# Optimization experiments

Measured on AMD Instinct MI355X. Metric: run time of the kernel, lower is better.

Reference implementation:

```python
"""Hybrid decoder block (1 layer): parallel head groups (Hymba-style) combining
(A) sliding-window grouped-query attention with learned per-head sinks and partial rotary, and
(B) a chunked causal gMLP spatial-gating unit, sharing ONE input projection and ONE output projection,
followed by a dense SwiGLU FFN. Post-norm with DeepNorm residual scaling.

Inputs:
  x          (BATCH, SEQ, D_MODEL) float32 residual stream (post-embedding)
  positions  (BATCH, SEQ) int32 token positions (used by rotary)
  parameters: see setup_inputs(); per-layer tensors carry a leading DEPTH axis.
Output:
  (BATCH, SEQ, D_MODEL)
"""
import jax, jax.numpy as jnp
from jax import lax

D_MODEL = 1024
BATCH = 8
SEQ = 4096
DEPTH = 1

MIX_WIDTH = D_MODEL
ATTN_WIDTH = MIX_WIDTH // 2
SGU_WIDTH = MIX_WIDTH - ATTN_WIDTH
HEAD_DIM = 64
N_Q_HEADS = ATTN_WIDTH // HEAD_DIM
N_KV_HEADS = 2
Q_PER_KV = N_Q_HEADS // N_KV_HEADS
KV_WIDTH = N_KV_HEADS * HEAD_DIM
WINDOW = 128
BLOCK = 128
ROPE_THETA = 500000.0
ROT_DIM = HEAD_DIM // 4
SGU_CHUNK = 128
N_SGU_GROUPS = 4
SGU_GROUP_DIM = SGU_WIDTH // N_SGU_GROUPS
D_FF = -(-8 * D_MODEL // (3 * 256)) * 256
IN_WIDTH = ATTN_WIDTH + 2 * KV_WIDTH + 2 * SGU_WIDTH
LN_EPS = 1e-5
ALPHA = (2.0 * DEPTH) ** 0.25
BETA = (8.0 * DEPTH) ** -0.25


def layer_norm(x, g, b):
    x32 = x.astype(jnp.float32)
    mu = jnp.mean(x32, axis=-1, keepdims=True)
    var = jnp.mean(jnp.square(x32 - mu), axis=-1, keepdims=True)
    y = (x32 - mu) * lax.rsqrt(var + LN_EPS) * g.astype(jnp.float32) + b.astype(jnp.float32)
    return y.astype(x.dtype)


def rope_tables(positions):
    inv_freq = ROPE_THETA ** (-jnp.arange(0, ROT_DIM, 2, dtype=jnp.float32) / ROT_DIM)
    ang = positions.astype(jnp.float32)[..., None] * inv_freq
    return jnp.cos(ang)[:, :, None, :], jnp.sin(ang)[:, :, None, :]


def apply_partial_rope(t, cos, sin):
    half = ROT_DIM // 2
    t1 = t[..., :half].astype(jnp.float32)
    t2 = t[..., half:ROT_DIM].astype(jnp.float32)
    rot = jnp.concatenate([t1 * cos - t2 * sin, t2 * cos + t1 * sin], axis=-1).astype(t.dtype)
    return jnp.concatenate([rot, t[..., ROT_DIM:]], axis=-1)


def sliding_window_attention(q, k, v, sinks):
    b, s = q.shape[0], q.shape[1]
    nb = s // BLOCK
    qb = q.reshape(b, nb, BLOCK, N_KV_HEADS, Q_PER_KV, HEAD_DIM)

    def band(t):
        cur = t.reshape(b, nb, BLOCK, N_KV_HEADS, HEAD_DIM)
        prev = jnp.pad(cur, ((0, 0), (1, 0), (0, 0), (0, 0), (0, 0)))[:, :-1]
        return jnp.concatenate([prev, cur], axis=2)

    kb, vb = band(k), band(v)
    scores = jnp.einsum('bnqkgd,bnskd->bnkgqs', qb, kb).astype(jnp.float32) * (HEAD_DIM ** -0.5)
    qi = jnp.arange(BLOCK)[:, None]
    kj = jnp.arange(2 * BLOCK)[None, :]
    rel = qi + BLOCK - kj
    kpos = jnp.arange(nb)[:, None, None] * BLOCK + kj - BLOCK
    allowed = (rel >= 0) & (rel < WINDOW) & (kpos >= 0)
    scores = jnp.where(allowed[None, :, None, None, :, :], scores, -1e30)
    sink = jnp.broadcast_to(
        sinks.astype(jnp.float32).reshape(N_KV_HEADS, Q_PER_KV)[None, None, :, :, None, None],
        scores.shape[:-1] + (1,))
    probs = jax.nn.softmax(jnp.concatenate([scores, sink], axis=-1), axis=-1)[..., :-1]
    out = jnp.einsum('bnkgqs,bnskd->bnqkgd', probs.astype(v.dtype), vb)
    return out.reshape(b, s, ATTN_WIDTH)


def spatial_gating(su, sv, ln_g, ln_b, w_s, b_s):
    b, s = su.shape[0], su.shape[1]
    nc = s // SGU_CHUNK
    u = jax.nn.gelu(su, approximate=False)
    vv = layer_norm(jax.nn.gelu(sv, approximate=False), ln_g, ln_b)
    vv = vv.reshape(b, nc, SGU_CHUNK, N_SGU_GROUPS, SGU_GROUP_DIM)
    causal = jnp.tril(jnp.ones((SGU_CHUNK, SGU_CHUNK), dtype=w_s.dtype))
    mixed = jnp.einsum('hts,bcshd->bcthd', w_s * causal, vv) + b_s.T[:, :, None]
    return u * mixed.reshape(b, s, SGU_WIDTH)


def swiglu(h, w_gate, w_up, w_down):
    return (jax.nn.silu(h @ w_gate) * (h @ w_up)) @ w_down


def setup_inputs(seed: int = 0) -> dict:
    key = jax.random.key(seed)
    ks = jax.random.split(key, 24)
    f32 = jnp.float32
    L = DEPTH

    def nrm(k, shape, scale):
        return jax.random.normal(k, shape, f32) * scale

    x = jax.random.normal(ks[0], (BATCH, SEQ, D_MODEL), f32)
    positions = jnp.broadcast_to(jnp.arange(SEQ, dtype=jnp.int32)[None, :], (BATCH, SEQ))
    col_scale = jnp.concatenate([
        jnp.ones((ATTN_WIDTH + KV_WIDTH,), f32),
        jnp.full((KV_WIDTH,), BETA, f32),
        jnp.full((2 * SGU_WIDTH,), BETA, f32)])
    w_in = nrm(ks[1], (L, D_MODEL, IN_WIDTH), D_MODEL ** -0.5) * col_scale
    return {
        "x": x,
        "positions": positions,
        "ln_in_g": 1.0 + nrm(ks[2], (D_MODEL,), 0.02),
        "ln_in_b": nrm(ks[3], (D_MODEL,), 0.02),
        "w_in": w_in,
        "b_in": nrm(ks[4], (L, IN_WIDTH), 0.02),
        "attn_sinks": nrm(ks[5], (L, N_Q_HEADS), 0.5),
        "sgu_ln_g": 1.0 + nrm(ks[6], (L, SGU_WIDTH), 0.02),
        "sgu_ln_b": nrm(ks[7], (L, SGU_WIDTH), 0.02),
        "sgu_w": nrm(ks[8], (L, N_SGU_GROUPS, SGU_CHUNK, SGU_CHUNK), 0.5 * SGU_CHUNK ** -0.5),
        "sgu_b": 1.0 + nrm(ks[9], (L, N_SGU_GROUPS, SGU_CHUNK), 0.1),
        "w_out": nrm(ks[10], (L, MIX_WIDTH, D_MODEL), BETA * MIX_WIDTH ** -0.5),
        "b_out": nrm(ks[11], (L, D_MODEL), 0.02),
        "ln_mix_g": 1.0 + nrm(ks[12], (L, D_MODEL), 0.02),
        "ln_mix_b": nrm(ks[13], (L, D_MODEL), 0.02),
        "w_gate": nrm(ks[14], (L, D_MODEL, D_FF), BETA * D_MODEL ** -0.5),
        "w_up": nrm(ks[15], (L, D_MODEL, D_FF), BETA * D_MODEL ** -0.5),
        "w_down": nrm(ks[16], (L, D_FF, D_MODEL), BETA * D_FF ** -0.5),
        "ln_ffn_g": 1.0 + nrm(ks[17], (L, D_MODEL), 0.02),
        "ln_ffn_b": nrm(ks[18], (L, D_MODEL), 0.02),
    }


def reference(x, positions, ln_in_g, ln_in_b, w_in, b_in, attn_sinks, sgu_ln_g, sgu_ln_b,
              sgu_w, sgu_b, w_out, b_out, ln_mix_g, ln_mix_b, w_gate, w_up, w_down,
              ln_ffn_g, ln_ffn_b):
    b, s, _ = x.shape
    cos, sin = rope_tables(positions)
    h = layer_norm(x, ln_in_g, ln_in_b)
    splits = [ATTN_WIDTH, ATTN_WIDTH + KV_WIDTH, ATTN_WIDTH + 2 * KV_WIDTH,
              ATTN_WIDTH + 2 * KV_WIDTH + SGU_WIDTH]
    for l in range(DEPTH):
        proj = h @ w_in[l] + b_in[l]
        q, k, v, su, sv = jnp.split(proj, splits, axis=-1)
        q = apply_partial_rope(q.reshape(b, s, N_Q_HEADS, HEAD_DIM), cos, sin)
        k = apply_partial_rope(k.reshape(b, s, N_KV_HEADS, HEAD_DIM), cos, sin)
        v = v.reshape(b, s, N_KV_HEADS, HEAD_DIM)
        attn = sliding_window_attention(q, k, v, attn_sinks[l])
        sgu = spatial_gating(su, sv, sgu_ln_g[l], sgu_ln_b[l], sgu_w[l], sgu_b[l])
        mix = jnp.concatenate([attn, sgu], axis=-1) @ w_out[l] + b_out[l]
        h = layer_norm(ALPHA * h + mix, ln_mix_g[l], ln_mix_b[l])
        ffn = swiglu(h, w_gate[l], w_up[l], w_down[l])
        h = layer_norm(ALPHA * h + ffn, ln_ffn_g[l], ln_ffn_b[l])
    return h
```

## Files before the change

### kernel.hip

```cpp
#include <hip/hip_runtime.h>
#include <hip/hip_cooperative_groups.h>
#include <cstdio>
#include <cstdint>
namespace cg = cooperative_groups;
namespace pg8 {
#define PG8_LAS __attribute__((address_space(3)))
typedef unsigned short bf16_t;
typedef short bf16x8 __attribute__((ext_vector_type(8)));
typedef float f32x4 __attribute__((ext_vector_type(4)));
typedef unsigned u32x4 __attribute__((ext_vector_type(4)));
constexpr int BM = 256, BK = 64, HALF = 128, HTB = HALF * BK * 2  , STAGE_BYTES = 8 * HTB, NXCD = 8, WGM = 8;

__host__ __device__ __forceinline__ int lds_byte(int r, int c) { const int st = (r >> 4) * 2 + (c >> 5), rr = r & 15, cc = c & 31, ob = rr * 64 + cc * 2; return st * 1024 + (ob ^ (((ob >> 9) & 1) << 5)); }
__host__ __device__ __forceinline__ void stage_rc(int b, int& R, int& C) { const int st = b / 1024, sb = b % 1024, swz = sb ^ (((sb >> 9) & 1) << 5); R = (st >> 1) * 16 + swz / 64; C = (st & 1) * 32 + (swz % 64) / 2; }
__host__ __device__ __forceinline__ int perm32(int rho) { const int n = rho >> 4, i = rho & 15; return 8 * (i >> 2) + 4 * n + (i & 3); }

struct Unit { int pm, pn; };
struct Gemm { const bf16_t* A; const bf16_t* Bt; int M, N, K; };

struct StaticOrder {
    int nM, nN, nwg, G, c;
    __host__ __device__ void init(int M, int N, int G_, int c_) { nM = M / BM; nN = N / BM; nwg = nM * nN; G = G_; c = c_; }
    __host__ __device__ bool next(int i, Unit& u) const {
        const long L = (long)i * G + c; if (L >= nwg) return false;
// ... 385 lines not shown

template <int MODE, int R>
__device__ __forceinline__ void ln_rows(Frame& F, const float* src, const float* g, const float* b, bf16* ob, float* st, float* of) {
    const int gw = F.bx * NWAVES + F.wave, NGW = F.G * NWAVES;
    f32x4 gv[4], bv[4];
#pragma unroll
    for (int j = 0; j < 4; ++j) { gv[j] = *((const f32x4*)g + F.lane + 64 * j); bv[j] = *((const f32x4*)b + F.lane + 64 * j); }
    for (int m0 = gw * R; m0 < M; m0 += NGW * R) {
        f32x4 v[R][4]; float s[R], q[R];
#pragma unroll
        for (int r = 0; r < R; ++r) { const f32x4* xr = (const f32x4*)(src + (size_t)(m0 + r) * D) + F.lane;
#pragma unroll
            for (int j = 0; j < 4; ++j) v[r][j] = __builtin_nontemporal_load(xr + 64 * j); }
#pragma unroll
        for (int r = 0; r < R; ++r) { s[r] = 0.f;
#pragma unroll
            for (int j = 0; j < 4; ++j) s[r] += (v[r][j].x + v[r][j].y) + (v[r][j].z + v[r][j].w); }
#pragma unroll
        for (int r = 0; r < R; ++r) s[r] = wave_sum_u(s[r]);
#pragma unroll
        for (int r = 0; r < R; ++r) { s[r] *= (1.f / D); q[r] = 0.f;
#pragma unroll
            for (int j = 0; j < 4; ++j) { v[r][j] = v[r][j] - s[r]; q[r] += (v[r][j].x * v[r][j].x + v[r][j].y * v[r][j].y) + (v[r][j].z * v[r][j].z + v[r][j].w * v[r][j].w); } }
#pragma unroll
        for (int r = 0; r < R; ++r) q[r] = wave_sum_u(q[r]);
#pragma unroll
        for (int r = 0; r < R; ++r) {
            const float rstd = 1.f / sqrtf(q[r] * (1.f / D) + LN_EPS); const int m = m0 + r;
            if (MODE == 0) {
                v2u* o8 = (v2u*)(ob + (size_t)m * D) + F.lane;
#pragma unroll
                for (int j = 0; j < 4; ++j) { const f32x4 y = v[r][j] * rstd * gv[j] + bv[j]; v2u w; w.x = pk2(y.x, y.y); w.y = pk2(y.z, y.w); o8[64 * j] = w; }
                if (F.lane == 0) { st[2 * m] = s[r]; st[2 * m + 1] = rstd; }
            } else {
                f32x4* o = (f32x4*)(of + (size_t)m * D) + F.lane;
#pragma unroll
                for (int j = 0; j < 4; ++j) o[64 * j] = v[r][j] * rstd * gv[j] + bv[j];
            }
        }
    }
}

template <int NP, int R>
__device__ __forceinline__ void chain_rows(Frame& F, const bf16* mix, const bf16* ffn, bf16* ob, float* of) {
    const int gw = F.bx * NWAVES + F.wave, NGW = F.G * NWAVES;
    int ln = F.lane; asm volatile("" : "+v"(ln));
    for (int m0 = gw * R; m0 < M; m0 += NGW * R) {
        f32x4 v[R][4]; v2u mw[R][4], fw[R][4]; float s[R], q[R];
#pragma unroll
        for (int r = 0; r < R; ++r) { const f32x4* xr = (const f32x4*)(F.x + (size_t)(m0 + r) * D) + ln; const v2u* mr = (const v2u*)(mix + (size_t)(m0 + r) * D) + ln;
#pragma unroll
            for (int j = 0; j < 4; ++j) { v[r][j] = __builtin_nontemporal_load(xr + 64 * j); mw[r][j] = __builtin_nontemporal_load(mr + 64 * j); }
        }
#pragma unroll
        for (int pass = 0; pass < NP; ++pass) {
            if (NP == 3 && pass == 1) {
#pragma unroll
                for (int r = 0; r < R; ++r) { const v2u* fr_ = (const v2u*)(ffn + (size_t)(m0 + r) * D) + ln;
#pragma unroll
                    for (int j = 0; j < 4; ++j) fw[r][j] = __builtin_nontemporal_load(fr_ + 64 * j); } }
#pragma unroll
            for (int r = 0; r < R; ++r) { s[r] = 0.f;
#pragma unroll
                for (int j = 0; j < 4; ++j) s[r] += (v[r][j].x + v[r][j].y) + (v[r][j].z + v[r][j].w); }
#pragma unroll
            for (int r = 0; r < R; ++r) s[r] = wave_sum_u(s[r]);
#pragma unroll
            for (int r = 0; r < R; ++r) { s[r] *= (1.f / D); q[r] = 0.f;
#pragma unroll
                for (int j = 0; j < 4; ++j) { v[r][j] = v[r][j] - s[r]; q[r] += (v[r][j].x * v[r][j].x + v[r][j].y * v[r][j].y) + (v[r][j].z * v[r][j].z + v[r][j].w * v[r][j].w); } }
#pragma unroll
            for (int r = 0; r < R; ++r) q[r] = wave_sum_u(q[r]);
            float rstd[R];
#pragma unroll
            for (int r = 0; r < R; ++r) rstd[r] = 1.f / sqrtf(q[r] * (1.f / D) + LN_EPS);
            asm volatile("" ::: "memory");
            const float* gp = pass == 0 ? F.ln_in_g : (pass == 1 ? F.ln_mix_g : F.ln_ffn_g); const float* bp = pass == 0 ? F.ln_in_b : (pass == 1 ? F.ln_mix_b : F.ln_ffn_b);
#pragma unroll
            for (int j = 0; j < 4; ++j) { const f32x4 gv = *((const f32x4*)gp + ln + 64 * j), bv = *((const f32x4*)bp + ln + 64 * j);
#pragma unroll
                for (int r = 0; r < R; ++r) {
                    const f32x4 y = v[r][j] * rstd[r] * gv + bv;
                    if (pass == 0) { const f32x4 a = (f32x4){bflo(mw[r][j].x), bfhi(mw[r][j].x), bflo(mw[r][j].y), bfhi(mw[r][j].y)}; v[r][j] = y * ALPHA + a; }
                    else if (pass == 1 && NP == 2) { v2u w; w.x = pk2(y.x, y.y); w.y = pk2(y.z, y.w); *((v2u*)(ob + (size_t)(m0 + r) * D) + ln + 64 * j) = w; }
                    else if (pass == 1) { const f32x4 a = (f32x4){bflo(fw[r][j].x), bfhi(fw[r][j].x), bflo(fw[r][j].y), bfhi(fw[r][j].y)}; v[r][j] = y * ALPHA + a; }
                    else __builtin_nontemporal_store(y, (f32x4*)(of + (size_t)(m0 + r) * D) + ln + 64 * j); } }
        }
    }
}

template <int NP, int R>
__device__ __forceinline__ void cr_load(const float* x, const bf16* mix, const bf16* ffn, int m0, int ln, f32x4 (&v)[R][4], v2u (&mw)[R][4], v2u (&fw)[R][4]) {
#pragma unroll
    for (int r = 0; r < R; ++r) { const f32x4* xr = (const f32x4*)(x + (size_t)(m0 + r) * D) + ln; const v2u* mr = (const v2u*)(mix + (size_t)(m0 + r) * D) + ln;
#pragma unroll
        for (int j = 0; j < 4; ++j) { v[r][j] = __builtin_nontemporal_load(xr + 64 * j); mw[r][j] = __builtin_nontemporal_load(mr + 64 * j); }
        if (NP == 3) { const v2u* fr_ = (const v2u*)(ffn + (size_t)(m0 + r) * D) + ln;
#pragma unroll
            for (int j = 0; j < 4; ++j) fw[r][j] = __builtin_nontemporal_load(fr_ + 64 * j); } }
}
template <int NP, int R>
__device__ __forceinline__ void cr_process(const LAS float* GBL, int m0, int ln, f32x4 (&v)[R][4], v2u (&mw)[R][4], v2u (&fw)[R][4], bf16* ob, float* of) {
    float s[R], q[R], rstd[R];
#pragma unroll
    for (int pass = 0; pass < NP; ++pass) {
#pragma unroll
        for (int r = 0; r < R; ++r) { s[r] = 0.f;
#pragma unroll
            for (int j = 0; j < 4; ++j) s[r] += (v[r][j].x + v[r][j].y) + (v[r][j].z + v[r][j].w); }
#pragma unroll
        for (int r = 0; r < R; ++r) s[r] = wave_sum_u(s[r]);
#pragma unroll
        for (int r = 0; r < R; ++r) { s[r] *= (1.f / D); q[r] = 0.f;
#pragma unroll
            for (int j = 0; j < 4; ++j) { v[r][j] = v[r][j] - s[r]; q[r] += (v[r][j].x * v[r][j].x + v[r][j].y * v[r][j].y) + (v[r][j].z * v[r][j].z + v[r][j].w * v[r][j].w); } }
#pragma unroll
        for (int r = 0; r < R; ++r) q[r] = wave_sum_u(q[r]);
#pragma unroll
        for (int r = 0; r < R; ++r) rstd[r] = 1.f / sqrtf(q[r] * (1.f / D) + LN_EPS);
#pragma unroll
        for (int j = 0; j < 4; ++j) { const f32x4 gv = *(const LAS f32x4*)(GBL + (2 * pass) * 1024 + ln * 4 + 256 * j), bv = *(const LAS f32x4*)(GBL + (2 * pass + 1) * 1024 + ln * 4 + 256 * j);
#pragma unroll
            for (int r = 0; r < R; ++r) {
                const f32x4 y = v[r][j] * rstd[r] * gv + bv;
                if (pass == 0) { const f32x4 a = (f32x4){bflo(mw[r][j].x), bfhi(mw[r][j].x), bflo(mw[r][j].y), bfhi(mw[r][j].y)}; v[r][j] = y * ALPHA + a; }
                else if (pass == 1 && NP == 2) { v2u w; w.x = pk2(y.x, y.y); w.y = pk2(y.z, y.w); *((v2u*)(ob + (size_t)(m0 + r) * D) + ln + 64 * j) = w; }
                else if (pass == 1) { const f32x4 a = (f32x4){bflo(fw[r][j].x), bfhi(fw[r][j].x), bflo(fw[r][j].y), bfhi(fw[r][j].y)}; v[r][j] = y * ALPHA + a; }
                else __builtin_nontemporal_store(y, (f32x4*)(of + (size_t)(m0 + r) * D) + ln + 64 * j); } }
    }
}
template <int NP, int R>
__device__ __forceinline__ void chain_rows2(Frame& F, const bf16* mix, const bf16* ffn, bf16* ob, float* of) {
    LAS float* GBL = (LAS float*)F.lds;
    for (int i = F.tid; i < 1024; i += NWAVES * 64) { GBL[i] = F.ln_in_g[i]; GBL[1024 + i] = F.ln_in_b[i]; GBL[2048 + i] = F.ln_mix_g[i]; GBL[3072 + i] = F.ln_mix_b[i];
        if (NP == 3) { GBL[4096 + i] = F.ln_ffn_g[i]; GBL[5120 + i] = F.ln_ffn_b[i]; } }
    __syncthreads();
    int ln = F.lane; asm volatile("" : "+v"(ln));
    const int step = F.G * NWAVES * R; int m0 = (F.bx * NWAVES + F.wave) * R;
    f32x4 va[R][4], vb[R][4]; v2u ma[R][4], mb[R][4], fa[R][4], fb[R][4];
    if (m0 < M) cr_load<NP, R>(F.x, mix, ffn, m0, ln, va, ma, fa);
    while (m0 < M) {
        asm volatile("" : "+v"(ln));
        int m1 = m0 + step; if (m1 < M) cr_load<NP, R>(F.x, mix, ffn, m1, ln, vb, mb, fb);
        cr_process<NP, R>(GBL, m0, ln, va, ma, fa, ob, of);
        m0 = m1; if (m0 >= M) break;
        asm volatile("" : "+v"(ln));
        m1 = m0 + step; if (m1 < M) cr_load<NP, R>(F.x, mix, ffn, m1, ln, va, ma, fa);
        cr_process<NP, R>(GBL, m0, ln, vb, mb, fb, ob, of);
        m0 = m1;
    }
    __syncthreads();
}

template <int R>
__device__ __forceinline__ void l0_process(const LAS float* GBL, int m0, int ln, f32x4 (&v)[R][4], bf16* ob, float* st) {
    float s[R], q[R], rstd[R];
#pragma unroll
    for (int r = 0; r < R; ++r) { s[r] = 0.f;
#pragma unroll
        for (int j = 0; j < 4; ++j) s[r] += (v[r][j].x + v[r][j].y) + (v[r][j].z + v[r][j].w); }
#pragma unroll
    for (int r = 0; r < R; ++r) s[r] = wave_sum_u(s[r]);
#pragma unroll
    for (int r = 0; r < R; ++r) { s[r] *= (1.f / D); q[r] = 0.f;
#pragma unroll
        for (int j = 0; j < 4; ++j) { v[r][j] = v[r][j] - s[r]; q[r] += (v[r][j].x * v[r][j].x + v[r][j].y * v[r][j].y) + (v[r][j].z * v[r][j].z + v[r][j].w * v[r][j].w); } }
#pragma unroll
    for (int r = 0; r < R; ++r) q[r] = wave_sum_u(q[r]);
#pragma unroll
    for (int r = 0; r < R; ++r) rstd[r] = 1.f / sqrtf(q[r] * (1.f / D) + LN_EPS);
#pragma unroll
    for (int j = 0; j < 4; ++j) { const f32x4 gv = *(const LAS f32x4*)(GBL + ln * 4 + 256 * j), bv = *(const LAS f32x4*)(GBL + 1024 + ln * 4 + 256 * j);
#pragma unroll
        for (int r = 0; r < R; ++r) { const f32x4 y = v[r][j] * rstd[r] * gv + bv; v2u w; w.x = pk2(y.x, y.y); w.y = pk2(y.z, y.w); *((v2u*)(ob + (size_t)(m0 + r) * D) + ln + 64 * j) = w; } }
    if (ln == 0) {
#pragma unroll
        for (int r = 0; r < R; ++r) { st[2 * (m0 + r)] = s[r]; st[2 * (m0 + r) + 1] = rstd[r]; } }
}
template <int R>
__device__ __forceinline__ void l0_load(const float* src, int m0, int ln, f32x4 (&v)[R][4]) {
#pragma unroll
    for (int r = 0; r < R; ++r) { const f32x4* xr = (const f32x4*)(src + (size_t)(m0 + r) * D) + ln;
#pragma unroll
        for (int j = 0; j < 4; ++j) v[r][j] = __builtin_nontemporal_load(xr + 64 * j); }
}
template <int R>
__device__ __forceinline__ void ln_rows2(Frame& F, const float* src, const float* g, const float* b, bf16* ob, float* st) {
    LAS float* GBL = (LAS float*)F.lds;
    __syncthreads();
    for (int i = F.tid; i < 1024; i += NWAVES * 64) { GBL[i] = g[i]; GBL[1024 + i] = b[i]; }
    __syncthreads();
    int ln = F.lane; asm volatile("" : "+v"(ln));
    const int step = F.G * NWAVES * R; int m0 = (F.bx * NWAVES + F.wave) * R;
    f32x4 va[R][4], vb[R][4];
    if (m0 < M) l0_load<R>(src, m0, ln, va);
    while (m0 < M) {
        asm volatile("" : "+v"(ln));
        int m1 = m0 + step; if (m1 < M) l0_load<R>(src, m1, ln, vb);
        l0_process<R>(GBL, m0, ln, va, ob, st);
        m0 = m1; if (m0 >= M) break;
        asm volatile("" : "+v"(ln));
        m1 = m0 + step; if (m1 < M) l0_load<R>(src, m1, ln, va);
        l0_process<R>(GBL, m0, ln, vb, ob, st);
        m0 = m1;
    }
    __syncthreads();
}

constexpr int I_IN = (D / 64) * (NIN / 32), I_O = (D / 64) * (D / 32), I_G = (D / 64) * (DFF / 32), I_D = (DFF / 64) * (D / 32);
constexpr int NITEMS = I_IN + I_O + 2 * I_G + I_D;
constexpr int NWG1 = (M / 256) * (NIN / 256);
__device__ __forceinline__ void transpose_dispatch(Frame& F, int it, LAS float* scr) {
    int r = it;
    if (r < I_IN) { p0_transpose_item(F.w_in, D, NIN, F.WinT, 0, scr, r, F.lane); return; } r -= I_IN;
    if (r < I_O) { p0_transpose_item(F.w_out, D, D, F.WoT, 0, scr, r, F.lane); return; } r -= I_O;
    if (r < I_G) { p0_transpose_item(F.w_gate, D, DFF, F.WguT, 1, scr, r, F.lane); return; } r -= I_G;
    if (r < I_G) { p0_transpose_item(F.w_up, D, DFF, F.WguT, 2, scr, r, F.lane); return; } r -= I_G;
    p0_transpose_item(F.w_down, DFF, D, F.WdT, 0, scr, r, F.lane);
}
__device__ __forceinline__ void p1_tail_transposes(Frame& F) {
    const int rem = NWG1 % F.G;
    if (rem == 0 || F.bx < rem) return;
    LAS float* scr = (LAS float*)(F.lds + F.wave * 16384);
    const int tw = (F.bx - rem) * NWAVES + F.wave, NTW = (F.G - rem) * NWAVES;
    for (int it = I_IN + tw; it < NITEMS; it += NTW) transpose_dispatch(F, it, scr);
}
__device__ __forceinline__ void p0_prologue(Frame& F) {
    LAS float* scr = (LAS float*)(F.lds + F.wave * 16384);
    const int gw = F.bx * NWAVES + F.wave, NGW = F.G * NWAVES;
    const int nit0 = (NWG1 % F.G == 0) ? NITEMS : I_IN;
    for (int it = gw; it < nit0; it += NGW) transpose_dispatch(F, it, scr);
    const int gt = F.bx * (NWAVES * 64) + F.tid, NGT = F.G * NWAVES * 64;
    for (int i = gt; i < 4 * 128 * 128 / 2; i += NGT) { const int e = 2 * i, t = (e >> 7) & 127, s = e & 127; const float a = F.sgu_w[e], b = F.sgu_w[e + 1];
        ((unsigned*)F.Wsb)[i] = pk2(s <= t ? a : 0.f, (s + 1) <= t ? b : 0.f); }
    for (int i = gt; i < M * 8; i += NGT) { const int row = i >> 3, k = i & 7;
        const float invf[8] = {1.0f, 0.1939227432012558f, 0.03760603070259094f, 0.007292664609849453f, 0.0014142135623842478f, 0.00027424818836152554f, 5.3182957344688475e-05f, 1.0313385246263351e-05f};
        float fv = invf[0];
#pragma unroll
        for (int q = 1; q < 8; ++q) fv = (k == q) ? invf[q] : fv;
        const float ang = (float)F.pos[row] * fv;
        double rev = (double)ang * 0.15915494309189535; rev -= __builtin_rint(rev);
        const float fr2 = 2.0f * (float)rev;
        typedef _Float16 h16x2 __attribute__((ext_vector_type(2)));
        h16x2 cs; cs.x = (_Float16)cospif(fr2); cs.y = (_Float16)sinpif(fr2);
        F.ROPE[(size_t)row * 8 + k] = __builtin_bit_cast(unsigned, cs); }
    ln_rows2<4>(F, F.x, F.ln_in_g, F.ln_in_b, F.XN, F.ST0);
}

#define MFMA16(a, b, c) __builtin_amdgcn_mfma_f32_16x16x32_bf16((a), (b), (c), 0, 0, 0)
constexpr int KS_LD = 72, VT_LD = 264;
constexpr int ATT_K_OFF = 0, ATT_V_OFF = 256 * KS_LD * 2;
__device__ __forceinline__ float h_lo(unsigned w) { return (float)__builtin_bit_cast(_Float16, (unsigned short)(w & 0xffffu)); }
__device__ __forceinline__ float h_hi(unsigned w) { return (float)__builtin_bit_cast(_Float16, (unsigned short)(w >> 16)); }
__device__ __forceinline__ v4u rope8(v4u w, v4u pw, v4u t0, v4u t1, float sg) {
    const unsigned tw[8] = {t0.x, t0.y, t0.z, t0.w, t1.x, t1.y, t1.z, t1.w};
    const unsigned ww[4] = {w.x, w.y, w.z, w.w}, pp[4] = {pw.x, pw.y, pw.z, pw.w};
    unsigned o[4];
#pragma unroll
    for (int e = 0; e < 4; ++e) {
        const float ra = bflo(ww[e]) * h_lo(tw[2 * e]) + sg * (bflo(pp[e]) * h_hi(tw[2 * e]));
        const float rb = bfhi(ww[e]) * h_lo(tw[2 * e + 1]) + sg * (bfhi(pp[e]) * h_hi(tw[2 * e + 1]));
        o[e] = pk2(ra, rb);
    }
    return (v4u){o[0], o[1], o[2], o[3]};
}
__device__ __forceinline__ void attn_unit(Frame& F, int unit) {
    const int kh = unit & 1, nb = (unit >> 1) & 31, b = unit >> 6;
    const int R0 = b * SEQ + nb * 128;
    LAS unsigned char* Ks = F.lds + ATT_K_OFF; LAS unsigned char* Vt = F.lds + ATT_V_OFF;
    const int tid = F.tid, lane = F.lane, fr = lane & 15, fq = lane >> 4;
    const int g = F.wave >> 1, qh = kh * 4 + g;
    const v4u Z4 = (v4u){0u, 0u, 0u, 0u};
    v4u qw[4], tq0[4], tq1[4]; bf16x8 q1[4];
#pragma unroll
    for (int rr = 0; rr < 4; ++rr) {
        const int r = (F.wave & 1) * 4 + rr;
        const bf16* qp = F.Qb + (size_t)(R0 + 16 * r + fr) * 512 + qh * 64 + fq * 8;
        qw[rr] = __builtin_nontemporal_load((const v4u*)(qp)); q1[rr] = __builtin_nontemporal_load((const bf16x8*)(qp + 32));
        tq0[rr] = Z4; tq1[rr] = Z4;
        if (fq < 2) { const unsigned* trow = F.ROPE + (size_t)(R0 + 16 * r + fr) * 8; tq0[rr] = *(const v4u*)trow; tq1[rr] = *(const v4u*)(trow + 4); }
    }
    v4u kw[4], kt0[4], kt1[4], vw[4];
#pragma unroll
    for (int i = 0; i < 4; ++i) {
        const int p = tid + 512 * i, key = p >> 3, ch = p & 7;
        const bool valid = (nb > 0 || key >= 128);
        kw[i] = Z4; kt0[i] = Z4; kt1[i] = Z4;
        if (valid) { kw[i] = *(const v4u*)(F.KVb + (size_t)(R0 - 128 + key) * 256 + kh * 64 + ch * 8);
            if (ch < 2) { const unsigned* trow = F.ROPE + (size_t)(R0 - 128 + key) * 8; kt0[i] = *(const v4u*)trow; kt1[i] = *(const v4u*)(trow + 4); } }
        const int keyv = p & 255, chv = p >> 8;
        vw[i] = Z4;
        if (nb > 0 || keyv >= 128) vw[i] = *(const v4u*)(F.KVb + (size_t)(R0 - 128 + keyv) * 256 + 128 + kh * 64 + chv * 8);
    }
#pragma unroll
    for (int i = 0; i < 4; ++i) {
        const int p = tid + 512 * i, key = p >> 3, ch = p & 7;
        v4u w = kw[i];
        v4u pw; pw.x = __shfl_xor(w.x, 1); pw.y = __shfl_xor(w.y, 1); pw.z = __shfl_xor(w.z, 1); pw.w = __shfl_xor(w.w, 1);
        if (ch < 2) w = rope8(w, pw, kt0[i], kt1[i], ch == 0 ? -1.f : 1.f);
        *(LAS v4u*)(Ks + (key * KS_LD + ch * 8) * 2) = w;
    }
#pragma unroll
    for (int i = 0; i < 4; ++i) {
        const int p = tid + 512 * i, key = p & 255, ch = p >> 8;
        const v4u w = vw[i];
        LAS unsigned short* vp = (LAS unsigned short*)(Vt + ((ch * 8) * VT_LD + key) * 2);
        vp[0 * VT_LD] = (unsigned short)(w.x & 0xffffu); vp[1 * VT_LD] = (unsigned short)(w.x >> 16);
        vp[2 * VT_LD] = (unsigned short)(w.y & 0xffffu); vp[3 * VT_LD] = (unsigned short)(w.y >> 16);
        vp[4 * VT_LD] = (unsigned short)(w.z & 0xffffu); vp[5 * VT_LD] = (unsigned short)(w.z >> 16);
        vp[6 * VT_LD] = (unsigned short)(w.w & 0xffffu); vp[7 * VT_LD] = (unsigned short)(w.w >> 16);
    }
    __syncthreads();
    const float sink2 = F.sinks[qh] * LOG2E;
#pragma unroll
    for (int rr = 0; rr < 4; ++rr) {
        const int r = (F.wave & 1) * 4 + rr;
        v4u qv = qw[rr];
        { v4u pw; pw.x = __shfl_xor(qv.x, 16); pw.y = __shfl_xor(qv.y, 16); pw.z = __shfl_xor(qv.z, 16); pw.w = __shfl_xor(qv.w, 16);
          if (fq < 2) qv = rope8(qv, pw, tq0[rr], tq1[rr], fq == 0 ? -1.f : 1.f); }
        const bf16x8 q0 = __builtin_bit_cast(bf16x8, qv);
        f32x4 sa[9];
#pragma unroll
        for (int t = 0; t < 9; ++t) {
            const LAS unsigned char* kp = Ks + ((16 * (r + t) + fr) * KS_LD + fq * 8) * 2;
            f32x4 a = (f32x4){0.f, 0.f, 0.f, 0.f};
            a = MFMA16(*(const LAS bf16x8*)(kp), q0, a);
            a = MFMA16(*(const LAS bf16x8*)(kp + 64), q1[rr], a);
            sa[t] = a;
        }
        float mx = sink2;
#pragma unroll
        for (int t = 0; t < 9; ++t) {
            const bool tile_ok = (nb > 0) || (r + t >= 8);
#pragma unroll
            for (int j = 0; j < 4; ++j) {
                const int diff = 16 * t + 4 * fq + j - fr;
                const bool ok = tile_ok && (diff >= 1) && (diff <= 128);
                const float s = ok ? sa[t][j] : -1e30f;
                sa[t][j] = s; mx = fmaxf(mx, s);
            }
        }
        mx = fmaxf(mx, __shfl_xor(mx, 16)); mx = fmaxf(mx, __shfl_xor(mx, 32));
        float sum = 0.f;
#pragma unroll
        for (int t = 0; t < 9; ++t)
#pragma unroll
            for (int j = 0; j < 4; ++j) { const float p = __builtin_amdgcn_exp2f(sa[t][j] - mx); sa[t][j] = p; sum += p; }
        sum += __shfl_xor(sum, 16); sum += __shfl_xor(sum, 32);
        sum += __builtin_amdgcn_exp2f(sink2 - mx);
        const float inv = 1.0f / sum;
        f32x4 oa[4];
#pragma unroll
        for (int dt = 0; dt < 4; ++dt) oa[dt] = (f32x4){0.f, 0.f, 0.f, 0.f};
#pragma unroll
        for (int kk = 0; kk < 5; ++kk) {
            const int t0 = 2 * kk, t1 = 2 * kk + 1;
            v4u pw; pw.x = pk2(sa[t0][0], sa[t0][1]); pw.y = pk2(sa[t0][2], sa[t0][3]);
            if (t1 < 9) { pw.z = pk2(sa[t1 < 9 ? t1 : 8][0], sa[t1 < 9 ? t1 : 8][1]); pw.w = pk2(sa[t1 < 9 ? t1 : 8][2], sa[t1 < 9 ? t1 : 8][3]); } else { pw.z = 0u; pw.w = 0u; }
            const bf16x8 pf = __builtin_bit_cast(bf16x8, pw);
            const int kc0 = 16 * (r + t0) + 4 * fq, kc1 = (t1 < 9) ? 16 * (r + t1) + 4 * fq : kc0;
#pragma unroll
            for (int dt = 0; dt < 4; ++dt) {
                const LAS unsigned char* vrow = Vt + ((dt * 16 + fr) * VT_LD) * 2;
                const s16x4 lo = *(const LAS s16x4*)(vrow + kc0 * 2), hi = *(const LAS s16x4*)(vrow + kc1 * 2);
                const bf16x8 vf = __builtin_shufflevector(lo, hi, 0, 1, 2, 3, 4, 5, 6, 7);
                oa[dt] = MFMA16(vf, pf, oa[dt]);
            }
        }
        bf16* op = F.CAT + (size_t)(R0 + 16 * r + fr) * 1024 + qh * 64 + 4 * fq;
#pragma unroll
        for (int dt = 0; dt < 4; ++dt) { v2u w; w.x = pk2(oa[dt][0] * inv, oa[dt][1] * inv); w.y = pk2(oa[dt][2] * inv, oa[dt][3] * inv); *(v2u*)(op + dt * 16) = w; }
    }
    __syncthreads();
}

constexpr int SG_LD = 136;
constexpr int SG_ST_OFF = 0, SG_W_OFF = 1024, SG_V_OFF = 1024 + 128 * SG_LD * 2, SG_GB_OFF = SG_V_OFF + 128 * SG_LD * 2;
__device__ __forceinline__ void sgu_unit(Frame& F, int unit) {
    const int R0 = unit * 128;
    LAS float* St = (LAS float*)(F.lds + SG_ST_OFF); LAS unsigned char* Wl = F.lds + SG_W_OFF; LAS unsigned char* Vv = F.lds + SG_V_OFF; LAS float* GB = (LAS float*)(F.lds + SG_GB_OFF);
    const int tid = F.tid, lane = F.lane, fr = lane & 15, fq = lane >> 4, w = F.wave;
    GB[tid] = F.sgu_g[tid]; GB[512 + tid] = F.sgu_b[tid];
    v4u wr_[4], gr_[4];
#define SG_LOAD(h) do { _Pragma("unroll") for (int i = 0; i < 4; ++i) { const int p = tid + 512 * i; \
        wr_[i] = *(const v4u*)(F.Wsb + (size_t)(h) * 16384 + (p >> 4) * 128 + (p & 15) * 8); \
        gr_[i] = *(const v4u*)(F.GV + (size_t)(R0 + (p & 127)) * 512 + (h) * 128 + (p >> 7) * 8); } } while (0)
    SG_LOAD(0);
#pragma unroll 1
    for (int i0 = 0; i0 < 16; i0 += 4) {
        float xv[4][8], s[4], q[4];
#pragma unroll
        for (int k = 0; k < 4; ++k) { const v4u raw = *(const v4u*)(F.GV + (size_t)(R0 + 16 * w + i0 + k) * 512 + lane * 8);
            xv[k][0] = bflo(raw.x); xv[k][1] = bfhi(raw.x); xv[k][2] = bflo(raw.y); xv[k][3] = bfhi(raw.y); xv[k][4] = bflo(raw.z); xv[k][5] = bfhi(raw.z); xv[k][6] = bflo(raw.w); xv[k][7] = bfhi(raw.w); }
#pragma unroll
        for (int k = 0; k < 4; ++k) { s[k] = 0.f;
#pragma unroll
            for (int e = 0; e < 8; ++e) s[k] += xv[k][e]; }
#pragma unroll
        for (int k = 0; k < 4; ++k) s[k] = wave_sum_u(s[k]);
#pragma unroll
        for (int k = 0; k < 4; ++k) { s[k] *= (1.f / 512.f); q[k] = 0.f;
#pragma unroll
            for (int e = 0; e < 8; ++e) { const float d = xv[k][e] - s[k]; q[k] += d * d; } }
#pragma unroll
        for (int k = 0; k < 4; ++k) q[k] = wave_sum_u(q[k]);
        if (lane == 0) {
#pragma unroll
            for (int k = 0; k < 4; ++k) { const int tok = 16 * w + i0 + k; St[2 * tok] = s[k]; St[2 * tok + 1] = 1.f / sqrtf(q[k] * (1.f / 512.f) + LN_EPS); } }
    }
    __syncthreads();
#pragma unroll 1
    for (int h = 0; h < 4; ++h) {
#pragma unroll
        for (int i = 0; i < 4; ++i) { const int p = tid + 512 * i, t = p >> 4, ch = p & 15;
            *(LAS v4u*)(Wl + (t * SG_LD + ch * 8) * 2) = wr_[i]; }
#pragma unroll
        for (int i = 0; i < 4; ++i) { const int p = tid + 512 * i, s = p & 127, cc = p >> 7;
            const v4u raw = gr_[i];
            const float mean = St[2 * s], rstd = St[2 * s + 1];
            const LAS float* gp = GB + h * 128 + cc * 8; const LAS float* bp = GB + 512 + h * 128 + cc * 8;
            const f32x4 g0 = *(const LAS f32x4*)gp, g1 = *(const LAS f32x4*)(gp + 4), b0 = *(const LAS f32x4*)bp, b1 = *(const LAS f32x4*)(bp + 4);
            const float xv[8] = {bflo(raw.x), bfhi(raw.x), bflo(raw.y), bfhi(raw.y), bflo(raw.z), bfhi(raw.z), bflo(raw.w), bfhi(raw.w)};
            const float gg[8] = {g0.x, g0.y, g0.z, g0.w, g1.x, g1.y, g1.z, g1.w}, bb[8] = {b0.x, b0.y, b0.z, b0.w, b1.x, b1.y, b1.z, b1.w};
            LAS unsigned short* vp = (LAS unsigned short*)(Vv + ((cc * 8) * SG_LD + s) * 2);
#pragma unroll
            for (int e = 0; e < 8; e += 2) { const unsigned pw = pk2((xv[e] - mean) * rstd * gg[e] + bb[e], (xv[e + 1] - mean) * rstd * gg[e + 1] + bb[e + 1]);
                vp[e * SG_LD] = (unsigned short)(pw & 0xffffu); vp[(e + 1) * SG_LD] = (unsigned short)(pw >> 16); }
        }
        __syncthreads();
        if (h < 3) SG_LOAD(h + 1);
        const int c4 = h * 128 + 16 * w + 4 * fq;
        v2u gu[8]; float bs[8];
#pragma unroll
        for (int tt = 0; tt < 8; ++tt) { const int tk = 16 * tt + fr; gu[tt] = __builtin_nontemporal_load((const v2u*)(F.GU + (size_t)(R0 + tk) * 512 + c4)); bs[tt] = F.sgu_bias[h * 128 + tk]; }
        f32x4 acc[8];
#pragma unroll
        for (int tt = 0; tt < 8; ++tt) acc[tt] = (f32x4){0.f, 0.f, 0.f, 0.f};
#pragma unroll
        for (int ks = 0; ks < 4; ++ks) {
            const bf16x8 af = *(const LAS bf16x8*)(Vv + ((16 * w + fr) * SG_LD + ks * 32 + fq * 8) * 2);
#pragma unroll
            for (int tt = 0; tt < 8; ++tt) if (tt >= 2 * ks) {
                const bf16x8 bfr = *(const LAS bf16x8*)(Wl + ((16 * tt + fr) * SG_LD + ks * 32 + fq * 8) * 2);
                acc[tt] = MFMA16(af, bfr, acc[tt]);
            }
        }
#pragma unroll
        for (int tt = 0; tt < 8; ++tt) { const int tk = 16 * tt + fr;
            v2u o; o.x = pk2(bflo(gu[tt].x) * (acc[tt][0] + bs[tt]), bfhi(gu[tt].x) * (acc[tt][1] + bs[tt])); o.y = pk2(bflo(gu[tt].y) * (acc[tt][2] + bs[tt]), bfhi(gu[tt].y) * (acc[tt][3] + bs[tt]));
            *(v2u*)(F.CAT + (size_t)(R0 + tk) * 1024 + 512 + c4) = o; }
        __syncthreads();
    }
#undef SG_LOAD
}

struct Args { const void* in[20]; float* out; unsigned char* ws; };
__global__ void __launch_bounds__(NWAVES * 64, 2) hybrid_fwd(Args args) {
    extern __shared__ __attribute__((aligned(16))) unsigned char lds[];
    cg::grid_group grid = cg::this_grid();
    Frame F;
    F.lds = (LAS unsigned char*)lds;
    F.tid = threadIdx.x; F.lane = F.tid & 63; F.wave = __builtin_amdgcn_readfirstlane(F.tid >> 6);
    F.G = gridDim.x; F.bx = blockIdx.x;
    unsigned char* ws = args.ws;
    F.x = (const float*)args.in[0]; F.pos = (const int*)args.in[1]; F.ln_in_g = (const float*)args.in[2]; F.ln_in_b = (const float*)args.in[3];
    F.w_in = (const float*)args.in[4]; F.b_in = (const float*)args.in[5]; F.sinks = (const float*)args.in[6]; F.sgu_g = (const float*)args.in[7]; F.sgu_b = (const float*)args.in[8];
    F.sgu_w = (const float*)args.in[9]; F.sgu_bias = (const float*)args.in[10]; F.w_out = (const float*)args.in[11]; F.b_out = (const float*)args.in[12];
    F.ln_mix_g = (const float*)args.in[13]; F.ln_mix_b = (const float*)args.in[14]; F.w_gate = (const float*)args.in[15]; F.w_up = (const float*)args.in[16]; F.w_down = (const float*)args.in[17];
    F.ln_ffn_g = (const float*)args.in[18]; F.ln_ffn_b = (const float*)args.in[19]; F.out = args.out;
    F.WinT = (bf16*)(ws + WS_WIN); F.WoT = (bf16*)(ws + WS_WO); F.WguT = (bf16*)(ws + WS_WGU); F.WdT = (bf16*)(ws + WS_WD); F.Wsb = (bf16*)(ws + WS_WS);
    F.ST0 = (float*)(ws + WS_ST0); F.ROPE = (unsigned*)(ws + WS_ROPE); F.MIX = (bf16*)(ws + WS_MIX); F.FFN = (bf16*)(ws + WS_FFN);
    F.XN = (bf16*)(ws + WS_XN); F.Qb = (bf16*)(ws + WS_Q); F.KVb = (bf16*)(ws + WS_KV); F.GU = (bf16*)(ws + WS_GU); F.GV = (bf16*)(ws + WS_GV);
    F.CAT = (bf16*)(ws + WS_CAT); F.ACT = (bf16*)(ws + WS_ACT);

    volatile LAS unsigned* bst = (volatile LAS unsigned*)(F.lds + LDS_BYTES - 64);
    if (F.tid < 16) bst[F.tid] = 0u;
    unsigned* barw = (unsigned*)(ws + WS_BAR);
    __syncthreads();
    XcdBarrier bar = xcd_barrier_post(barw, bst);
    if (args.ws == nullptr) grid.sync();
    p0_prologue(F);
#define GRID_BAR() xcd_barrier(bar)
    GRID_BAR();
    { pg8::Gemm g{F.XN, F.WinT, M, NIN, D}; pg8::StaticOrder S; S.init(M, NIN, F.G, F.bx);
      pg8::EpiIn E{F.Qb, F.KVb, F.GU, F.GV, F.b_in, QSCALE};
      pg8::gemm_phase<pg8::EpiIn, pg8::StaticOrder, true, true>(F.lds, g, S, E); }
    p1_tail_transposes(F);
    GRID_BAR();
    for (int u = F.bx; u < BATCH * 32; u += F.G) sgu_unit(F, u);
    for (int u = F.bx; u < BATCH * 32 * 2; u += F.G) attn_unit(F, u);
    GRID_BAR();
    { pg8::Gemm g{F.CAT, F.WoT, M, D, D}; pg8::StaticOrder S; S.init(M, D, F.G, F.bx);
      pg8::EpiPlainBf16 E{F.MIX, D, F.b_out};
      pg8::gemm_phase<pg8::EpiPlainBf16, pg8::StaticOrder, false, true>(F.lds, g, S, E); }
    GRID_BAR();
    chain_rows2<2, 2>(F, F.MIX, nullptr, F.XN, nullptr);
    GRID_BAR();
    { pg8::Gemm g{F.XN, F.WguT, M, NGU, D}; pg8::StaticOrder S; S.init(M, NGU, F.G, F.bx);
      pg8::EpiSwiglu E{F.ACT, DFF};
      pg8::gemm_phase<pg8::EpiSwiglu, pg8::StaticOrder, false, true>(F.lds, g, S, E); }
    GRID_BAR();
    { pg8::Gemm g{F.ACT, F.WdT, M, D, DFF}; pg8::StaticOrder S; S.init(M, D, F.G, F.bx);
      pg8::EpiPlainBf16 E{F.FFN, D, nullptr};
      pg8::gemm_phase<pg8::EpiPlainBf16, pg8::StaticOrder, false, true>(F.lds, g, S, E); }
    GRID_BAR();
    chain_rows2<3, 2>(F, F.MIX, F.FFN, nullptr, F.out);
}

extern "C" void kernel_launch(void* const* d_in, const int* in_sizes, int n_in, void* d_out, int out_size, void* d_ws, size_t ws_size, hipStream_t stream) {
    static int grid = 0;
    if (grid == 0) {
        if (n_in != 20 || in_sizes[0] != M * D || out_size != M * D || ws_size < WS_END) { fprintf(stderr, "kernel_launch: unexpected shapes (n_in %d, in0 %d, out %d, ws %zu)\n", n_in, n_in > 0 ? in_sizes[0] : -1, out_size, ws_size); grid = -1; return; }
        int dev = 0, cus = 0, per_cu = 0;
        (void)hipGetDevice(&dev); (void)hipDeviceGetAttribute(&cus, hipDeviceAttributeMultiprocessorCount, dev);
        if (hipFuncSetAttribute((const void*)hybrid_fwd, hipFuncAttributeMaxDynamicSharedMemorySize, LDS_BYTES) != hipSuccess) { fprintf(stderr, "kernel_launch: hipFuncSetAttribute failed\n"); grid = -1; return; }
        if (hipOccupancyMaxActiveBlocksPerMultiprocessor(&per_cu, (const void*)hybrid_fwd, NWAVES * 64, LDS_BYTES) != hipSuccess || per_cu < 1) { fprintf(stderr, "kernel_launch: occupancy query says %d\n", per_cu); per_cu = 1; }
        (void)hipGetLastError();
        grid = cus * per_cu;
    }
    if (grid < 0) return;
    Args a{};
    for (int i = 0; i < 20; ++i) a.in[i] = d_in[i];
    a.out = (float*)d_out; a.ws = (unsigned char*)d_ws;
    if (hipMemsetAsync((char*)d_ws + WS_BAR, 0, 16384, stream) != hipSuccess) { fprintf(stderr, "kernel_launch: memset failed\n"); return; }
    void* kargs[] = {&a};
    const hipError_t e = hipLaunchCooperativeKernel((const void*)hybrid_fwd, dim3(grid), dim3(NWAVES * 64), kargs, LDS_BYTES, stream);
    if (e != hipSuccess) fprintf(stderr, "kernel_launch: cooperative launch failed: %s (grid %d)\n", hipGetErrorString(e), grid);
}
```

Measured before the change: 882.2 us.

## Restructure SGU unit: register-resident LayerNorm, swizzled LDS with transpose reads, prefetch gates

The spatial-gating unit now loads each wave's 16 token rows into registers once and applies the LayerNorm there. The normalized bf16 rows go to a row-major swizzled LDS buffer, and the MFMA A operand is fetched with ds_read_b64_tr_b16 transpose reads. This replaces the scalar transposed LDS stores, the shared stats and gamma/beta staging, and one full barrier. Gate and bias loads are double-buffered one head ahead. The fp32 input LayerNorm switches from the removed ln_rows2 helper to the generic ln_rows with 8 rows per wave. The changes raise register pressure, and the transpose-read helper waits on lgkmcnt after every read, which may serialize LDS traffic.

```diff
diff --git a/kernel.hip b/kernel.hip
--- a/kernel.hip
+++ b/kernel.hip
@@ -561,61 +561,6 @@
     __syncthreads();
 }
 
-template <int R>
-__device__ __forceinline__ void l0_process(const LAS float* GBL, int m0, int ln, f32x4 (&v)[R][4], bf16* ob, float* st) {
-    float s[R], q[R], rstd[R];
-#pragma unroll
-    for (int r = 0; r < R; ++r) { s[r] = 0.f;
-#pragma unroll
-        for (int j = 0; j < 4; ++j) s[r] += (v[r][j].x + v[r][j].y) + (v[r][j].z + v[r][j].w); }
-#pragma unroll
-    for (int r = 0; r < R; ++r) s[r] = wave_sum_u(s[r]);
-#pragma unroll
-    for (int r = 0; r < R; ++r) { s[r] *= (1.f / D); q[r] = 0.f;
-#pragma unroll
-        for (int j = 0; j < 4; ++j) { v[r][j] = v[r][j] - s[r]; q[r] += (v[r][j].x * v[r][j].x + v[r][j].y * v[r][j].y) + (v[r][j].z * v[r][j].z + v[r][j].w * v[r][j].w); } }
-#pragma unroll
-    for (int r = 0; r < R; ++r) q[r] = wave_sum_u(q[r]);
-#pragma unroll
-    for (int r = 0; r < R; ++r) rstd[r] = 1.f / sqrtf(q[r] * (1.f / D) + LN_EPS);
-#pragma unroll
-    for (int j = 0; j < 4; ++j) { const f32x4 gv = *(const LAS f32x4*)(GBL + ln * 4 + 256 * j), bv = *(const LAS f32x4*)(GBL + 1024 + ln * 4 + 256 * j);
-#pragma unroll
-        for (int r = 0; r < R; ++r) { const f32x4 y = v[r][j] * rstd[r] * gv + bv; v2u w; w.x = pk2(y.x, y.y); w.y = pk2(y.z, y.w); *((v2u*)(ob + (size_t)(m0 + r) * D) + ln + 64 * j) = w; } }
-    if (ln == 0) {
-#pragma unroll
-        for (int r = 0; r < R; ++r) { st[2 * (m0 + r)] = s[r]; st[2 * (m0 + r) + 1] = rstd[r]; } }
-}
-template <int R>
-__device__ __forceinline__ void l0_load(const float* src, int m0, int ln, f32x4 (&v)[R][4]) {
-#pragma unroll
-    for (int r = 0; r < R; ++r) { const f32x4* xr = (const f32x4*)(src + (size_t)(m0 + r) * D) + ln;
-#pragma unroll
-        for (int j = 0; j < 4; ++j) v[r][j] = __builtin_nontemporal_load(xr + 64 * j); }
-}
-template <int R>
-__device__ __forceinline__ void ln_rows2(Frame& F, const float* src, const float* g, const float* b, bf16* ob, float* st) {
-    LAS float* GBL = (LAS float*)F.lds;
-    __syncthreads();
-    for (int i = F.tid; i < 1024; i += NWAVES * 64) { GBL[i] = g[i]; GBL[1024 + i] = b[i]; }
-    __syncthreads();
-    int ln = F.lane; asm volatile("" : "+v"(ln));
-    const int step = F.G * NWAVES * R; int m0 = (F.bx * NWAVES + F.wave) * R;
-    f32x4 va[R][4], vb[R][4];
-    if (m0 < M) l0_load<R>(src, m0, ln, va);
-    while (m0 < M) {
-        asm volatile("" : "+v"(ln));
-        int m1 = m0 + step; if (m1 < M) l0_load<R>(src, m1, ln, vb);
-        l0_process<R>(GBL, m0, ln, va, ob, st);
-        m0 = m1; if (m0 >= M) break;
-        asm volatile("" : "+v"(ln));
-        m1 = m0 + step; if (m1 < M) l0_load<R>(src, m1, ln, va);
-        l0_process<R>(GBL, m0, ln, vb, ob, st);
-        m0 = m1;
-    }
-    __syncthreads();
-}
-
 constexpr int I_IN = (D / 64) * (NIN / 32), I_O = (D / 64) * (D / 32), I_G = (D / 64) * (DFF / 32), I_D = (DFF / 64) * (D / 32);
 constexpr int NITEMS = I_IN + I_O + 2 * I_G + I_D;
 constexpr int NWG1 = (M / 256) * (NIN / 256);
@@ -653,7 +598,7 @@
         typedef _Float16 h16x2 __attribute__((ext_vector_type(2)));
         h16x2 cs; cs.x = (_Float16)cospif(fr2); cs.y = (_Float16)sinpif(fr2);
         F.ROPE[(size_t)row * 8 + k] = __builtin_bit_cast(unsigned, cs); }
-    ln_rows2<4>(F, F.x, F.ln_in_g, F.ln_in_b, F.XN, F.ST0);
+    ln_rows<0, 8>(F, F.x, F.ln_in_g, F.ln_in_b, F.XN, F.ST0, nullptr);
 }
 
 #define MFMA16(a, b, c) __builtin_amdgcn_mfma_f32_16x16x32_bf16((a), (b), (c), 0, 0, 0)
@@ -783,23 +728,32 @@
     __syncthreads();
 }
 
+#define LDS_BARRIER() do { asm volatile("s_waitcnt lgkmcnt(0)" ::: "memory"); __builtin_amdgcn_s_barrier(); asm volatile("" ::: "memory"); } while (0)
 constexpr int SG_LD = 136;
-constexpr int SG_ST_OFF = 0, SG_W_OFF = 1024, SG_V_OFF = 1024 + 128 * SG_LD * 2, SG_GB_OFF = SG_V_OFF + 128 * SG_LD * 2;
+constexpr int SG_W_OFF = 0, SG_V_OFF = 128 * SG_LD * 2;
+__device__ __forceinline__ unsigned sg_off(unsigned row, unsigned ch) { return 256u * row + 16u * (ch ^ (((row & 3u) << 2) | ((row >> 2) & 3u))); }
+__device__ __forceinline__ v2u tr_read_b64(unsigned addr) { v2u r; asm volatile("ds_read_b64_tr_b16 %0, %1\n\ts_waitcnt lgkmcnt(0)" : "=&v"(r) : "v"(addr) : "memory"); return r; }
 __device__ __forceinline__ void sgu_unit(Frame& F, int unit) {
     const int R0 = unit * 128;
-    LAS float* St = (LAS float*)(F.lds + SG_ST_OFF); LAS unsigned char* Wl = F.lds + SG_W_OFF; LAS unsigned char* Vv = F.lds + SG_V_OFF; LAS float* GB = (LAS float*)(F.lds + SG_GB_OFF);
-    const int tid = F.tid, lane = F.lane, fr = lane & 15, fq = lane >> 4, w = F.wave;
-    GB[tid] = F.sgu_g[tid]; GB[512 + tid] = F.sgu_b[tid];
-    v4u wr_[4], gr_[4];
-#define SG_LOAD(h) do { _Pragma("unroll") for (int i = 0; i < 4; ++i) { const int p = tid + 512 * i; \
-        wr_[i] = *(const v4u*)(F.Wsb + (size_t)(h) * 16384 + (p >> 4) * 128 + (p & 15) * 8); \
-        gr_[i] = *(const v4u*)(F.GV + (size_t)(R0 + (p & 127)) * 512 + (h) * 128 + (p >> 7) * 8); } } while (0)
-    SG_LOAD(0);
-#pragma unroll 1
+    LAS unsigned char* Wl = F.lds + SG_W_OFF; LAS unsigned char* Vv = F.lds + SG_V_OFF;
+    int tid_ = F.tid; asm volatile("" : "+v"(tid_));
+    const int tid = tid_, lane = tid & 63, fr = lane & 15, fq = lane >> 4, w = F.wave;
+    v4u gr[16];
+#pragma unroll
+    for (int i = 0; i < 16; ++i) gr[i] = *(const v4u*)(F.GV + (size_t)(R0 + 16 * w + i) * 512 + lane * 8);
+    const f32x4 lg0 = *(const f32x4*)(F.sgu_g + lane * 8), lg1 = *(const f32x4*)(F.sgu_g + lane * 8 + 4), lb0 = *(const f32x4*)(F.sgu_b + lane * 8), lb1 = *(const f32x4*)(F.sgu_b + lane * 8 + 4);
+    v4u wr_[4]; v2u gu[2][8]; float bs[2][8];
+#define SG_LOADW(h) do { _Pragma("unroll") for (int i = 0; i < 4; ++i) { const int p = tid + 512 * i; \
+        wr_[i] = *(const v4u*)(F.Wsb + (size_t)(h) * 16384 + (p >> 4) * 128 + (p & 15) * 8); } } while (0)
+#define GU_LOAD(h) do { _Pragma("unroll") for (int tt = 0; tt < 8; ++tt) { const int tk = 16 * tt + fr; \
+        gu[(h) & 1][tt] = __builtin_nontemporal_load((const v2u*)(F.GU + (size_t)(R0 + tk) * 512 + (h) * 128 + 16 * w + 4 * fq)); bs[(h) & 1][tt] = F.sgu_bias[(h) * 128 + tk]; } } while (0)
+    SG_LOADW(0);
+    const float gg[8] = {lg0.x, lg0.y, lg0.z, lg0.w, lg1.x, lg1.y, lg1.z, lg1.w}, bb[8] = {lb0.x, lb0.y, lb0.z, lb0.w, lb1.x, lb1.y, lb1.z, lb1.w};
+#pragma unroll
     for (int i0 = 0; i0 < 16; i0 += 4) {
         float xv[4][8], s[4], q[4];
 #pragma unroll
-        for (int k = 0; k < 4; ++k) { const v4u raw = *(const v4u*)(F.GV + (size_t)(R0 + 16 * w + i0 + k) * 512 + lane * 8);
+        for (int k = 0; k < 4; ++k) { const v4u raw = gr[i0 + k];
             xv[k][0] = bflo(raw.x); xv[k][1] = bfhi(raw.x); xv[k][2] = bflo(raw.y); xv[k][3] = bfhi(raw.y); xv[k][4] = bflo(raw.z); xv[k][5] = bfhi(raw.z); xv[k][6] = bflo(raw.w); xv[k][7] = bfhi(raw.w); }
 #pragma unroll
         for (int k = 0; k < 4; ++k) { s[k] = 0.f;
@@ -810,44 +764,43 @@
 #pragma unroll
         for (int k = 0; k < 4; ++k) { s[k] *= (1.f / 512.f); q[k] = 0.f;
 #pragma unroll
-            for (int e = 0; e < 8; ++e) { const float d = xv[k][e] - s[k]; q[k] += d * d; } }
+            for (int e = 0; e < 8; ++e) { xv[k][e] -= s[k]; q[k] += xv[k][e] * xv[k][e]; } }
 #pragma unroll
         for (int k = 0; k < 4; ++k) q[k] = wave_sum_u(q[k]);
-        if (lane == 0) {
-#pragma unroll
-            for (int k = 0; k < 4; ++k) { const int tok = 16 * w + i0 + k; St[2 * tok] = s[k]; St[2 * tok + 1] = 1.f / sqrtf(q[k] * (1.f / 512.f) + LN_EPS); } }
-    }
-    __syncthreads();
-#pragma unroll 1
+#pragma unroll
+        for (int k = 0; k < 4; ++k) { const float rstd = 1.f / sqrtf(q[k] * (1.f / 512.f) + LN_EPS);
+            v4u o; o.x = pk2(xv[k][0] * rstd * gg[0] + bb[0], xv[k][1] * rstd * gg[1] + bb[1]); o.y = pk2(xv[k][2] * rstd * gg[2] + bb[2], xv[k][3] * rstd * gg[3] + bb[3]);
+            o.z = pk2(xv[k][4] * rstd * gg[4] + bb[4], xv[k][5] * rstd * gg[5] + bb[5]); o.w = pk2(xv[k][6] * rstd * gg[6] + bb[6], xv[k][7] * rstd * gg[7] + bb[7]);
+            gr[i0 + k] = o; }
+    }
+    GU_LOAD(0);
+    const unsigned vbase = (unsigned)(size_t)Vv;
+    unsigned tra[4][2];
+#pragma unroll
+    for (int ks = 0; ks < 4; ++ks)
+#pragma unroll
+        for (int tq = 0; tq < 2; ++tq) { const unsigned q = (unsigned)(lane & 15) >> 2, p = (unsigned)lane & 3u, row = 32u * ks + 8u * (unsigned)fq + 4u * tq + q;
+            tra[ks][tq] = vbase + sg_off(row, 2u * (unsigned)w + (p >> 1)) + 8u * (p & 1u); }
+#pragma unroll
     for (int h = 0; h < 4; ++h) {
 #pragma unroll
         for (int i = 0; i < 4; ++i) { const int p = tid + 512 * i, t = p >> 4, ch = p & 15;
             *(LAS v4u*)(Wl + (t * SG_LD + ch * 8) * 2) = wr_[i]; }
-#pragma unroll
-        for (int i = 0; i < 4; ++i) { const int p = tid + 512 * i, s = p & 127, cc = p >> 7;
-            const v4u raw = gr_[i];
-            const float mean = St[2 * s], rstd = St[2 * s + 1];
-            const LAS float* gp = GB + h * 128 + cc * 8; const LAS float* bp = GB + 512 + h * 128 + cc * 8;
-            const f32x4 g0 = *(const LAS f32x4*)gp, g1 = *(const LAS f32x4*)(gp + 4), b0 = *(const LAS f32x4*)bp, b1 = *(const LAS f32x4*)(bp + 4);
-            const float xv[8] = {bflo(raw.x), bfhi(raw.x), bflo(raw.y), bfhi(raw.y), bflo(raw.z), bfhi(raw.z), bflo(raw.w), bfhi(raw.w)};
-            const float gg[8] = {g0.x, g0.y, g0.z, g0.w, g1.x, g1.y, g1.z, g1.w}, bb[8] = {b0.x, b0.y, b0.z, b0.w, b1.x, b1.y, b1.z, b1.w};
-            LAS unsigned short* vp = (LAS unsigned short*)(Vv + ((cc * 8) * SG_LD + s) * 2);
-#pragma unroll
-            for (int e = 0; e < 8; e += 2) { const unsigned pw = pk2((xv[e] - mean) * rstd * gg[e] + bb[e], (xv[e + 1] - mean) * rstd * gg[e + 1] + bb[e + 1]);
-                vp[e * SG_LD] = (unsigned short)(pw & 0xffffu); vp[(e + 1) * SG_LD] = (unsigned short)(pw >> 16); }
-        }
-        __syncthreads();
-        if (h < 3) SG_LOAD(h + 1);
+        if (fq == h) {
+#pragma unroll
+            for (int i = 0; i < 16; ++i) *(LAS v4u*)(Vv + sg_off((unsigned)(16 * w + i), (unsigned)fr)) = gr[i];
+        }
+        LDS_BARRIER();
+        if (h < 3) { SG_LOADW(h + 1); GU_LOAD(h + 1); }
         const int c4 = h * 128 + 16 * w + 4 * fq;
-        v2u gu[8]; float bs[8];
-#pragma unroll
-        for (int tt = 0; tt < 8; ++tt) { const int tk = 16 * tt + fr; gu[tt] = __builtin_nontemporal_load((const v2u*)(F.GU + (size_t)(R0 + tk) * 512 + c4)); bs[tt] = F.sgu_bias[h * 128 + tk]; }
         f32x4 acc[8];
 #pragma unroll
         for (int tt = 0; tt < 8; ++tt) acc[tt] = (f32x4){0.f, 0.f, 0.f, 0.f};
 #pragma unroll
         for (int ks = 0; ks < 4; ++ks) {
-            const bf16x8 af = *(const LAS bf16x8*)(Vv + ((16 * w + fr) * SG_LD + ks * 32 + fq * 8) * 2);
+            const v2u a0 = tr_read_b64(tra[ks][0]), a1 = tr_read_b64(tra[ks][1]);
+            const v4u aw = (v4u){a0.x, a0.y, a1.x, a1.y};
+            const bf16x8 af = __builtin_bit_cast(bf16x8, aw);
 #pragma unroll
             for (int tt = 0; tt < 8; ++tt) if (tt >= 2 * ks) {
                 const bf16x8 bfr = *(const LAS bf16x8*)(Wl + ((16 * tt + fr) * SG_LD + ks * 32 + fq * 8) * 2);
@@ -855,12 +808,13 @@
             }
         }
 #pragma unroll
-        for (int tt = 0; tt < 8; ++tt) { const int tk = 16 * tt + fr;
-            v2u o; o.x = pk2(bflo(gu[tt].x) * (acc[tt][0] + bs[tt]), bfhi(gu[tt].x) * (acc[tt][1] + bs[tt])); o.y = pk2(bflo(gu[tt].y) * (acc[tt][2] + bs[tt]), bfhi(gu[tt].y) * (acc[tt][3] + bs[tt]));
+        for (int tt = 0; tt < 8; ++tt) { const int tk = 16 * tt + fr; const v2u gw2 = gu[h & 1][tt]; const float bsv = bs[h & 1][tt];
+            v2u o; o.x = pk2(bflo(gw2.x) * (acc[tt][0] + bsv), bfhi(gw2.x) * (acc[tt][1] + bsv)); o.y = pk2(bflo(gw2.y) * (acc[tt][2] + bsv), bfhi(gw2.y) * (acc[tt][3] + bsv));
             *(v2u*)(F.CAT + (size_t)(R0 + tk) * 1024 + 512 + c4) = o; }
-        __syncthreads();
-    }
-#undef SG_LOAD
+        LDS_BARRIER();
+    }
+#undef SG_LOADW
+#undef GU_LOAD
 }
 
 struct Args { const void* in[20]; float* out; unsigned char* ws; };
```

Measured after the change: 869.7 us, median of 2. Within noise of the previous version (-1.4%).
